# Optimization experiments

Measured on AMD Instinct MI355X. Metric: run time of the kernel, lower is better.

Reference implementation:

```python
import math
import jax, jax.numpy as jnp
from jax import lax

D_MODEL = 1024
BATCH = 8
SEQ = 4096
DEPTH = 4

CHUNK = 64
Q_BLOCK = 128
N_EVEN = (DEPTH + 1) // 2
N_ODD = DEPTH // 2
EPS = 1e-6

RET_HEADS = 4
RET_DK = 64
RET_DV = 128
ROPE_BASE = 10000.0

SSD_HEADS = 8
SSD_HEAD_DIM = 64
SSD_INNER = SSD_HEADS * SSD_HEAD_DIM
SSD_GROUPS = 2
SSD_STATE = 64
SSD_CONV = 4
SSD_CONV_DIM = SSD_INNER + 2 * SSD_GROUPS * SSD_STATE
SSD_NORM_GROUP = SSD_INNER // SSD_GROUPS

HG_HEADS = 4
HG_DK = 128
HG_DV = 128

FOX_HEADS = 4
FOX_DIM = 128

FFN_HIDDEN = -(-8 * D_MODEL // (3 * 256)) * 256

AB_SIZES = (RET_HEADS * RET_DK, RET_HEADS * RET_DK, RET_HEADS * RET_DV, RET_HEADS * RET_DV,
            SSD_INNER, SSD_CONV_DIM, SSD_HEADS)
AB_IN = sum(AB_SIZES)
AB_OUT = RET_HEADS * RET_DV + SSD_INNER
CD_SIZES = (HG_HEADS * HG_DK, HG_HEADS * HG_DK, HG_HEADS * HG_DV, HG_HEADS * HG_DV,
            FOX_HEADS * FOX_DIM, FOX_HEADS * FOX_DIM, FOX_HEADS * FOX_DIM, FOX_HEADS)
CD_IN = sum(CD_SIZES)
CD_OUT = HG_HEADS * HG_DV + FOX_HEADS * FOX_DIM


def rmsnorm(x, w):
    xf = x.astype(jnp.float32)
    y = xf * lax.rsqrt(jnp.mean(xf * xf, axis=-1, keepdims=True) + EPS)
    return (y * w.astype(jnp.float32)).astype(x.dtype)


def split_cols(h, sizes):
    offs, acc = [], 0
    for s in sizes[:-1]:
        acc += s
        offs.append(acc)
    return jnp.split(h, offs, axis=-1)


def to_heads(t, n):
    b, t_len, _ = t.shape
    return t.reshape(b, t_len, n, -1).transpose(0, 2, 1, 3)


def merge_heads(t):
    b, n, t_len, d = t.shape
    return t.transpose(0, 2, 1, 3).reshape(b, t_len, n * d)


def rotary_every_two(x):
    t_len, d = x.shape[2], x.shape[3]
    half = d // 2
    freqs = ROPE_BASE ** (-jnp.linspace(0.0, 1.0, half, dtype=jnp.float32))
    ang = jnp.arange(t_len, dtype=jnp.float32)[:, None] * freqs[None, :]
    cos, sin = jnp.cos(ang), jnp.sin(ang)
    xf = x.astype(jnp.float32).reshape(x.shape[:-1] + (half, 2))
    x1, x2 = xf[..., 0], xf[..., 1]
    out = jnp.stack([x1 * cos - x2 * sin, x1 * sin + x2 * cos], axis=-1)
    return out.reshape(x.shape).astype(x.dtype)


def chunk_recurrence(q, k, v, log_a):
    b_, h_, t_len, dk = q.shape
    dv = v.shape[-1]
    n_chunks = t_len // CHUNK
    per_channel = log_a.ndim == 4

    def to_chunks(a):
        return jnp.moveaxis(a.reshape(a.shape[:2] + (n_chunks, CHUNK) + a.shape[3:]), 2, 0)

    causal = jnp.tril(jnp.ones((CHUNK, CHUNK), dtype=bool))

    def step(state, inp):
        qi, ki, vi, li = inp
        cum = jnp.cumsum(li.astype(jnp.float32), axis=2)
        if per_channel:
            diff = cum[:, :, :, None, :] - cum[:, :, None, :, :]
            decay = jnp.exp(jnp.where(causal[:, :, None], diff, -jnp.inf))
            scores = jnp.einsum('bhid,bhjd,bhijd->bhij', qi, ki, decay)
            q_in = qi * jnp.exp(cum)
            k_out = ki * jnp.exp(cum[:, :, -1:] - cum)
            a_last = jnp.exp(cum[:, :, -1])[..., None]
        else:
            diff = cum[:, :, :, None] - cum[:, :, None, :]
            decay = jnp.exp(jnp.where(causal, diff, -jnp.inf))
            scores = jnp.einsum('bhid,bhjd->bhij', qi, ki) * decay
            q_in = qi * jnp.exp(cum)[..., None]
            k_out = ki * jnp.exp(cum[:, :, -1:] - cum)[..., None]
            a_last = jnp.exp(cum[:, :, -1])[..., None, None]
        out = (jnp.einsum('bhij,bhjv->bhiv', scores, vi)
               + jnp.einsum('bhid,bhdv->bhiv', q_in, state))
        state = a_last * state + jnp.einsum('bhjd,bhjv->bhdv', k_out, vi)
        return state, out

    state0 = jnp.zeros((b_, h_, dk, dv), jnp.float32)
    _, out = lax.scan(step, state0, (to_chunks(q), to_chunks(k), to_chunks(v), to_chunks(log_a)))
    return jnp.moveaxis(out, 0, 2).reshape(b_, h_, t_len, dv).astype(v.dtype)


def retention_mixer(rq, rk, rv, rg, gn_w):
    q = rotary_every_two(to_heads(rq, RET_HEADS))
    k = rotary_every_two(to_heads(rk, RET_HEADS)) * (RET_DK ** -0.5)
    v = to_heads(rv, RET_HEADS)
    log_gamma = jnp.log1p(-jnp.exp2(-5.0 - jnp.arange(RET_HEADS, dtype=jnp.float32)))
    log_a = jnp.broadcast_to(log_gamma[None, :, None], q.shape[:3])
    o = chunk_recurrence(q, k, v, log_a).astype(jnp.float32)
    mu = jnp.mean(o, axis=-1, keepdims=True)
    var = jnp.mean(jnp.square(o - mu), axis=-1, keepdims=True)
    o = (o - mu) * lax.rsqrt(var + EPS) * gn_w[:, None, :].astype(jnp.float32)
    return merge_heads(o).astype(rg.dtype) * jax.nn.silu(rg)


def ssd_mixer(z, xbc, dt_raw, conv_w, conv_b, dt_bias, a_log, d_skip, norm_w):
    xbc = lax.conv_general_dilated(xbc, conv_w[:, None, :], window_strides=(1,),
                                   padding=[(SSD_CONV - 1, 0)],
                                   dimension_numbers=('NWC', 'WIO', 'NWC'),
                                   feature_group_count=SSD_CONV_DIM)
    xbc = jax.nn.silu(xbc + conv_b)
    xs, bm, cm = split_cols(xbc, (SSD_INNER, SSD_GROUPS * SSD_STATE, SSD_GROUPS * SSD_STATE))
    v = to_heads(xs, SSD_HEADS)
    rep = SSD_HEADS // SSD_GROUPS
    bm = jnp.repeat(to_heads(bm, SSD_GROUPS), rep, axis=1)
    cm = jnp.repeat(to_heads(cm, SSD_GROUPS), rep, axis=1)
    dt = jax.nn.softplus(dt_raw.astype(jnp.float32) + dt_bias.astype(jnp.float32))
    dt = dt.transpose(0, 2, 1)
    log_a = dt * (-jnp.exp(a_log.astype(jnp.float32)))[None, :, None]
    y = chunk_recurrence(cm, bm * dt[..., None], v, log_a) + d_skip[None, :, None, None] * v
    y = merge_heads(y) * jax.nn.silu(z)
    b_, t_len, _ = y.shape
    yg = y.reshape(b_, t_len, SSD_GROUPS, SSD_NORM_GROUP)
    yg = rmsnorm(yg, jnp.ones((SSD_NORM_GROUP,), y.dtype)).reshape(b_, t_len, SSD_INNER)
    return yg * norm_w


def hgrn2_mixer(hq, hf, hi, hg, lower_bound, norm_w):
    q = to_heads(hq, HG_HEADS)
    zf = to_heads(hf, HG_HEADS).astype(jnp.float32)
    lb = lower_bound.reshape(HG_HEADS, 1, HG_DK)
    f = lb + (1.0 - lb) * jax.nn.sigmoid(zf)
    k = (1.0 - lb) * jax.nn.sigmoid(-zf)
    o = chunk_recurrence(q, k, to_heads(hi, HG_HEADS), jnp.log(f))
    o = rmsnorm(o, norm_w)
    return merge_heads(o) * jax.nn.silu(hg)


def fox_mixer(fq, fk, fv, f_raw, f_bias, qn_w, kn_w):
    q = rmsnorm(to_heads(fq, FOX_HEADS), qn_w)
    k = rmsnorm(to_heads(fk, FOX_HEADS), kn_w)
    v = to_heads(fv, FOX_HEADS)
    log_f = jax.nn.log_sigmoid(f_raw.astype(jnp.float32) + f_bias.astype(jnp.float32))
    cum_f = jnp.cumsum(log_f.transpose(0, 2, 1), axis=-1)
    scale = FOX_DIM ** -0.5
    t_len = q.shape[2]
    outs = []
    for start in range(0, t_len, Q_BLOCK):
        end = start + Q_BLOCK
        s = jnp.einsum('bhqd,bhkd->bhqk', q[:, :, start:end], k[:, :, :end]).astype(jnp.float32)
        s = s * scale + cum_f[:, :, start:end, None] - cum_f[:, :, None, :end]
        mask = (start + jnp.arange(Q_BLOCK))[:, None] >= jnp.arange(end)[None, :]
        p = jax.nn.softmax(jnp.where(mask, s, -jnp.inf), axis=-1)
        outs.append(jnp.einsum('bhqk,bhkd->bhqd', p.astype(v.dtype), v[:, :, :end]))
    return merge_heads(jnp.concatenate(outs, axis=2))


def swiglu(u, w_gate, w_up, w_down):
    return (jax.nn.silu(u @ w_gate) * (u @ w_up)) @ w_down


def setup_inputs(seed: int = 0) -> dict:
    key = jax.random.key(seed)
    ks = jax.random.split(key, 24)
    f32 = jnp.float32

    def nrm(k, shape, scale):
        return jax.random.normal(k, shape, f32) * scale

    def gain(k, shape):
        return 1.0 + 0.1 * jax.random.normal(k, shape, f32)

    dt0 = jnp.exp(jax.random.uniform(ks[12], (N_EVEN, SSD_HEADS), f32,
                                     math.log(1e-3), math.log(1e-1)))
    return {
        "x": nrm(ks[0], (BATCH, SEQ, D_MODEL), 1.0),
        "norm_mix": gain(ks[1], (DEPTH, D_MODEL)),
        "norm_ffn": gain(ks[2], (DEPTH, D_MODEL)),
        "ffn_w_gate": nrm(ks[3], (DEPTH, D_MODEL, FFN_HIDDEN), D_MODEL ** -0.5),
        "ffn_w_up": nrm(ks[4], (DEPTH, D_MODEL, FFN_HIDDEN), D_MODEL ** -0.5),
        "ffn_w_down": nrm(ks[5], (DEPTH, FFN_HIDDEN, D_MODEL), FFN_HIDDEN ** -0.5),
        "ab_w_in": nrm(ks[6], (N_EVEN, D_MODEL, AB_IN), D_MODEL ** -0.5),
        "ab_w_out": nrm(ks[7], (N_EVEN, AB_OUT, D_MODEL), AB_OUT ** -0.5),
        "ret_gn_w": gain(ks[8], (N_EVEN, RET_HEADS, RET_DV)),
        "ssd_conv_w": nrm(ks[9], (N_EVEN, SSD_CONV, SSD_CONV_DIM), SSD_CONV ** -0.5),
        "ssd_conv_b": nrm(ks[10], (N_EVEN, SSD_CONV_DIM), 0.02),
        "ssd_dt_bias": dt0 + jnp.log(-jnp.expm1(-dt0)),
        "ssd_a_log": jnp.log(jax.random.uniform(ks[11], (N_EVEN, SSD_HEADS), f32, 1.0, 16.0)),
        "ssd_d": gain(ks[13], (N_EVEN, SSD_HEADS)),
        "ssd_norm_w": gain(ks[14], (N_EVEN, SSD_INNER)),
        "cd_w_in": nrm(ks[15], (N_ODD, D_MODEL, CD_IN), D_MODEL ** -0.5),
        "cd_w_out": nrm(ks[16], (N_ODD, CD_OUT, D_MODEL), CD_OUT ** -0.5),
        "hg_lb_logits": nrm(ks[17], (N_ODD, HG_HEADS * HG_DK), 0.1),
        "hg_norm_w": gain(ks[18], (N_ODD, HG_DV)),
        "fox_f_bias": jax.random.uniform(ks[19], (N_ODD, FOX_HEADS), f32, 1.0, 5.0),
        "fox_q_norm_w": gain(ks[20], (N_ODD, FOX_DIM)),
        "fox_k_norm_w": gain(ks[21], (N_ODD, FOX_DIM)),
    }


def reference(x, norm_mix, norm_ffn, ffn_w_gate, ffn_w_up, ffn_w_down,
              ab_w_in, ab_w_out, ret_gn_w, ssd_conv_w, ssd_conv_b, ssd_dt_bias,
              ssd_a_log, ssd_d, ssd_norm_w, cd_w_in, cd_w_out, hg_lb_logits,
              hg_norm_w, fox_f_bias, fox_q_norm_w, fox_k_norm_w):
    lb_cum = jnp.cumsum(jax.nn.softmax(hg_lb_logits.astype(jnp.float32), axis=0), axis=0)
    lower_bounds = lb_cum - lb_cum[:1]

    h = x
    for layer in range(DEPTH):
        j = layer // 2
        u = rmsnorm(h, norm_mix[layer])
        if layer % 2 == 0:
            rq, rk, rv, rg, z, xbc, dt_raw = split_cols(u @ ab_w_in[j], AB_SIZES)
            y_ret = retention_mixer(rq, rk, rv, rg, ret_gn_w[j])
            y_ssd = ssd_mixer(z, xbc, dt_raw, ssd_conv_w[j], ssd_conv_b[j], ssd_dt_bias[j],
                              ssd_a_log[j], ssd_d[j], ssd_norm_w[j])
            h = h + jnp.concatenate([y_ret, y_ssd], axis=-1) @ ab_w_out[j]
        else:
            hq, hf, hi, hg, fq, fk, fv, f_raw = split_cols(u @ cd_w_in[j], CD_SIZES)
            y_hg = hgrn2_mixer(hq, hf, hi, hg, lower_bounds[j], hg_norm_w[j])
            y_fox = fox_mixer(fq, fk, fv, f_raw, fox_f_bias[j], fox_q_norm_w[j], fox_k_norm_w[j])
            h = h + jnp.concatenate([y_hg, y_fox], axis=-1) @ cd_w_out[j]
        u = rmsnorm(h, norm_ffn[layer])
        h = h + swiglu(u, ffn_w_gate[layer], ffn_w_up[layer], ffn_w_down[layer])
    return h
```

## Files before the change

### kernel.hip

```cpp
#include <hip/hip_runtime.h>
#include <hip/hip_cooperative_groups.h>
#include <cstdio>
#include <cstdint>
#include <cmath>
namespace cg = cooperative_groups;
#ifndef RU_STAGE
#define RU_STAGE 1
#endif
#ifndef RU_G
#define RU_G 1
#endif
#ifndef RU_O
#define RU_O 1
#endif
#ifndef RU_FIN
#define RU_FIN 1
#endif
__device__ __forceinline__ int tid_fresh() { int t = threadIdx.x; asm volatile("" : "+v"(t)); return t; }
__device__ __forceinline__ int bid_fresh() { int t = blockIdx.x; asm volatile("" : "+s"(t)); return t; }
__device__ __forceinline__ int gdim_fresh() { int t = gridDim.x; asm volatile("" : "+s"(t)); return t; }
namespace pg8 {
#define PG8_LAS __attribute__((address_space(3)))
typedef unsigned short bf16_t;
typedef short bf16x8 __attribute__((ext_vector_type(8)));
typedef float f32x4 __attribute__((ext_vector_type(4)));
typedef unsigned u32x4 __attribute__((ext_vector_type(4)));
constexpr int BM = 256, BK = 64, HALF = 128, HTB = HALF * BK * 2  , STAGE_BYTES = 8 * HTB, NXCD = 8, WGM = 4;

__host__ __device__ __forceinline__ int lds_byte(int r, int c) { const int st = (r >> 4) * 2 + (c >> 5), rr = r & 15, cc = c & 31, ob = rr * 64 + cc * 2; return st * 1024 + (ob ^ (((ob >> 9) & 1) << 5)); }
__host__ __device__ __forceinline__ void stage_rc(int b, int& R, int& C) { const int st = b / 1024, sb = b % 1024, swz = sb ^ (((sb >> 9) & 1) << 5); R = (st >> 1) * 16 + swz / 64; C = (st & 1) * 32 + (swz % 64) / 2; }
__host__ __device__ __forceinline__ int perm32(int rho) { const int n = rho >> 4, i = rho & 15; return 8 * (i >> 2) + 4 * n + (i & 3); }

struct Unit { int pm, pn; };
struct Gemm { const bf16_t* A; const bf16_t* Bt; int M, N, K; };

struct StaticOrder {
    int nM, nN, nwg, G, c;
    __host__ __device__ void init(int M, int N, int G_, int c_) { nM = M / BM; nN = N / BM; nwg = nM * nN; G = G_; c = c_; }
    __host__ __device__ bool next(int i, Unit& u) const {
        const long L = (long)i * G + c; if (L >= nwg) return false;
        int wgid = (int)L; { const int q = nwg / NXCD, r = nwg % NXCD, xcd = wgid % NXCD, off = wgid / NXCD; wgid = (xcd < r ? xcd * (q + 1) : r * (q + 1) + (xcd - r) * q) + off; }
        const int nig = WGM * nN, gid = wgid / nig, fm = gid * WGM, gsz = (nM - fm) < WGM ? (nM - fm) : WGM;
        u.pm = fm + ((wgid % nig) % gsz); u.pn = (wgid % nig) / gsz; return true;
    }
    __device__ __forceinline__ void a_ready(const Unit&) const {}
    __device__ __forceinline__ void done(const Unit&) const {}
};

__device__ __forceinline__ unsigned cvt_pk_bf16(float lo, float hi) { unsigned r; asm volatile("v_cvt_pk_bf16_f32 %0, %1, %2" : "=v"(r) : "v"(lo), "v"(hi)); return r; }
typedef float f32x2 __attribute__((ext_vector_type(2)));
__device__ __forceinline__ f32x2 gelu_pk(f32x2 v) {
    const f32x2 av = __builtin_elementwise_abs(v), d = av * 0.2316418882f + 1.0f;
    f32x2 t; t.x = __builtin_amdgcn_rcpf(d.x); t.y = __builtin_amdgcn_rcpf(d.y);
    f32x2 q = t * 0.5307027145f + (-0.7265760135f); q = q * t + 0.7107068705f; q = q * t + (-0.142248368f); q = q * t + 0.127414796f; q = q * t;
    const f32x2 s = (v * v) * (-0.72134752044f);
    f32x2 e; e.x = __builtin_amdgcn_exp2f(s.x); e.y = __builtin_amdgcn_exp2f(s.y);
    const f32x2 m = v * (q * e), r = v - m;
    f32x2 o; o.x = v.x < 0.f ? m.x : r.x; o.y = v.y < 0.f ? m.y : r.y; return o;
}

template <int ACT  > struct EpiBf16 {
    static constexpr bool PERM = true, AFTER_DRAIN = false; static_assert(ACT == 0 || ACT == 1, "EpiBf16: ACT is 0 (none) or 1 (gelu_pk)");
    bf16_t* O; int ldc; const float* bias; int split_cols; size_t split_stride; float scale0;
    __device__ __forceinline__ void operator()(const f32x4 (&acc)[2][2][4][2], const Unit& u, int wr, int wc, int fr, int fq) const {
        const int row0 = u.pm * BM + wr * 64 + fr; int colt = u.pn * BM; bf16_t* base = O;
        float sc = 1.f; if (split_cols) { const int t = colt / split_cols; base += (size_t)t * split_stride; colt -= t * split_cols; if (t == 0) sc = scale0; }
        const int col0 = colt + wc * 32 + 8 * fq, bcol0 = u.pn * BM + wc * 32 + 8 * fq;
        f32x4 bv[2][2];
#pragma unroll
        for (int bj = 0; bj < 2; ++bj)
#pragma unroll
            for (int n = 0; n < 2; ++n) bv[bj][n] = bias ? *(const f32x4*)(bias + bcol0 + bj * HALF + 4 * n) : (f32x4){0.f, 0.f, 0.f, 0.f};
#pragma unroll
        for (int ai = 0; ai < 2; ++ai)
#pragma unroll
            for (int m = 0; m < 4; ++m) { bf16_t* rowp = base + (size_t)(row0 + ai * HALF + m * 16) * ldc + col0;
#pragma unroll
                for (int bj = 0; bj < 2; ++bj) { f32x4 v0 = acc[ai][bj][m][0] + bv[bj][0], v1 = acc[ai][bj][m][1] + bv[bj][1];
                    if (ACT == 1) { f32x2 a = gelu_pk((f32x2){v0[0], v0[1]}), b = gelu_pk((f32x2){v0[2], v0[3]}), c = gelu_pk((f32x2){v1[0], v1[1]}), d = gelu_pk((f32x2){v1[2], v1[3]});
                        v0 = (f32x4){a.x, a.y, b.x, b.y}; v1 = (f32x4){c.x, c.y, d.x, d.y}; }
                    v0 = v0 * sc; v1 = v1 * sc; u32x4 w; w.x = cvt_pk_bf16(v0[0], v0[1]); w.y = cvt_pk_bf16(v0[2], v0[3]); w.z = cvt_pk_bf16(v1[0], v1[1]); w.w = cvt_pk_bf16(v1[2], v1[3]);
                    *(u32x4*)(rowp + bj * HALF) = w; } }
    }
};

template <class Epi, class Sched, bool ALIGN_EPI = false, bool SP2 = false>
__device__ __forceinline__ void gemm_phase(PG8_LAS unsigned char* lds, const Gemm g, const Sched& S, const Epi& E) {
    const int tid = tid_fresh(), wid = __builtin_amdgcn_readfirstlane(tid >> 6), lane = tid & 63, wr = wid >> 2, wc = wid & 3, fr = lane & 15, fq = lane >> 4;
    const int K = g.K, nt = K / BK;
    unsigned voffA[2], voffB[2];
#pragma unroll
    for (int i = 0; i < 2; ++i) { int R, C; stage_rc(tid * 16 + i * 8192, R, C); const int Rb = Epi::PERM ? ((R & ~31) + perm32(R & 31)) : R;
        voffA[i] = (unsigned)(R * K + C) * 2u; voffB[i] = (unsigned)(Rb * K + C) * 2u; }
    const size_t kstep = (size_t)(BK * 2);
    const size_t hstep = (size_t)HALF * K * 2;
    const size_t tstep = 2 * hstep;
    const unsigned ldsw = (unsigned)wid * 1024u;
    const int aoff = lds_byte(wr * 64 + fr, fq * 8), boff = lds_byte(wc * 32 + fr, fq * 8);
#define PG8_SA(b, h) (((b) * 2 + (h)) * HTB)
#define PG8_SB(b, h) ((4 + (b) * 2 + (h)) * HTB)
#define PG8_STAGE(bufoff, gbase, voff) do { _Pragma("unroll") for (int _i = 0; _i < 2; ++_i) \
        __builtin_amdgcn_global_load_lds((const unsigned*)((const char*)(gbase) + (voff)[_i]), (PG8_LAS unsigned*)(lds + (bufoff) + ldsw + _i * 8192), 16, 0, 0); } while (0)
#define PG8_LDA(dst, b, h) do { _Pragma("unroll") for (int m = 0; m < 4; ++m) _Pragma("unroll") for (int k = 0; k < 2; ++k) dst[m][k] = *(const PG8_LAS bf16x8*)(lds + PG8_SA(b, h) + aoff + m * 2048 + k * 1024); } while (0)
#define PG8_LDB(dst, b, h) do { _Pragma("unroll") for (int n = 0; n < 2; ++n) _Pragma("unroll") for (int k = 0; k < 2; ++k) dst[n][k] = *(const PG8_LAS bf16x8*)(lds + PG8_SB(b, h) + boff + n * 2048 + k * 1024); } while (0)
#define PG8_MMA(ai, bj, At, Bt) do { __builtin_amdgcn_s_setprio(1); _Pragma("unroll") for (int m = 0; m < 4; ++m) _Pragma("unroll") for (int n = 0; n < 2; ++n) _Pragma("unroll") for (int k = 0; k < 2; ++k) \
        acc[ai][bj][m][n] = __builtin_amdgcn_mfma_f32_16x16x32_bf16(Bt[n][k], At[m][k], acc[ai][bj][m][n], 0, 0, 0); __builtin_amdgcn_s_setprio(0); } while (0)
#define PG8_WAIT_V(n) asm volatile("s_waitcnt vmcnt(" #n ")" ::: "memory")
#define PG8_WAIT_L(n) asm volatile("s_waitcnt lgkmcnt(" #n ")" ::: "memory")
#define PG8_BAR __builtin_amdgcn_s_barrier()
#define PG8_SCHED __builtin_amdgcn_sched_barrier(0)
// ... 1276 lines not shown
                    sacc = __builtin_amdgcn_mfma_f32_32x32x16_bf16(af, bfr, sacc, 0, 0, 0); }
                bf16* dp = DS + (size_t)c * (DV * 64) + (32 * svb + l31) * 64 + 32 * sdb + 4 * hi;
#pragma unroll
                for (int g4 = 0; g4 < 4; ++g4) { u32x2 w; w.x = pk2(sacc[4 * g4], sacc[4 * g4 + 1]); w.y = pk2(sacc[4 * g4 + 2], sacc[4 * g4 + 3]); *(u32x2*)(dp + 8 * g4) = w; }
            }
            LBAR();
        } else {
            unsigned rg[4]; u32x4 rgA, rgB;
            if (MODE == 0) { const bf16* gp = BIG + BIGX((size_t)b * T_ + c * 64 + (tid >> 3), 1024 + h * 128 + (tid & 7) * 16); rgA = *(const u32x4*)gp; rgB = *(const u32x4*)(gp + 8);
            } else {
#pragma unroll
                for (int k = 0; k < 4; ++k) { const int idx = tid + 512 * k; rg[k] = *(const unsigned*)(BIG + BIGX((size_t)b * T_ + c * 64 + (idx >> 5), 1536 + h * 64 + 2 * (idx & 31))); }
            }
            for (int rg_ = 0; rg_ < RU_G; ++rg_) {
            if (wave < 3) {
                const int jb = (wave == 2) ? 1 : 0, ib = (wave == 0) ? 0 : 1;
                f32x16 acc;
#pragma unroll
                for (int r = 0; r < 16; ++r) acc[r] = 0.f;
#pragma unroll
                for (int s = 0; s < 4; ++s) { const bf16x8_t af = *(const bf16x8_t*)(lds + OFF_KN + (32 * jb + l31) * RS + (16 * s + 8 * hi) * 2), bfr = *(const bf16x8_t*)(lds + OFF_QN + (32 * ib + l31) * RS + (16 * s + 8 * hi) * 2);
                    acc = __builtin_amdgcn_mfma_f32_32x32x16_bf16(af, bfr, acc, 0, 0, 0); }
                const int i = 32 * ib + l31; const float cum_i = (MODE == 1) ? cumL[i] : 0.f;
#pragma unroll
                for (int g4 = 0; g4 < 4; ++g4) { const int j0 = 32 * jb + 8 * g4 + 4 * hi; float v[4];
                    f32x4 cj = (f32x4){0.f, 0.f, 0.f, 0.f}; if (MODE == 1) cj = *(const f32x4*)(cumL + j0);
#pragma unroll
                    for (int e = 0; e < 4; ++e) { const int jj = j0 + e; const float ex = (MODE == 0) ? (float)(i - jj) * lg2gamma : (cum_i - cj[e]) * LOG2E;
                        v[e] = (jj <= i) ? acc[4 * g4 + e] * __builtin_amdgcn_exp2f(ex) : 0.f; }
                    u32x2 w; w.x = pk2(v[0], v[1]); w.y = pk2(v[2], v[3]);
                    *(u32x2*)(lds + OFF_P + i * RS + j0 * 2) = w; }
            }
            LBAR();
            }
            for (int ro_ = 0; ro_ < RU_O; ++ro_) {
            if (MODE == 0 || wave < 4) {
                const int ib = wave & 1, vb = (wave >> 1) & 3;
                f32x16 acc;
#pragma unroll
                for (int r = 0; r < 16; ++r) acc[r] = 0.f;
#pragma unroll
                for (int s = 0; s < 4; ++s) { const bf16x8_t af = *(const bf16x8_t*)(lds + OFF_P + (32 * ib + l31) * RS + (16 * s + 8 * hi) * 2), bfr = *(const bf16x8_t*)(lds + OFF_VT + (32 * vb + l31) * RS + (((2 * s + hi) ^ ((l31 >> 3) & 7) ^ ((4 * vb) & 7)) * 16));
                    acc = __builtin_amdgcn_mfma_f32_32x32x16_bf16(af, bfr, acc, 0, 0, 0); }
#pragma unroll
                for (int s = 0; s < 4; ++s) { const bf16x8_t af = *(const bf16x8_t*)(lds + OFF_QT + (32 * ib + l31) * RS + (16 * s + 8 * hi) * 2), bfr = *(const bf16x8_t*)(lds + OFF_ST + (32 * vb + l31) * RS + (16 * s + 8 * hi) * 2);
                    acc = __builtin_amdgcn_mfma_f32_32x32x16_bf16(af, bfr, acc, 0, 0, 0); }
                if (MODE == 1) {
#pragma unroll
                    for (int g4 = 0; g4 < 4; ++g4) { const u32x2 xv = *(const u32x2*)(lds + OFF_VT + (32 * vb + l31) * RS + (((4 * ib + g4) ^ ((l31 >> 3) & 7) ^ ((4 * vb) & 7)) * 16) + 8 * hi);
                        acc[4 * g4] += Dh * bflo(xv.x); acc[4 * g4 + 1] += Dh * bfhi(xv.x); acc[4 * g4 + 2] += Dh * bflo(xv.y); acc[4 * g4 + 3] += Dh * bfhi(xv.y); }
                }
#pragma unroll
                for (int r = 0; r < 16; ++r) *(float*)(lds + OFF_OB + (32 * ib + crow16(r, hi)) * OBS + (32 * vb + l31) * 4) = acc[r];
            }
            LBAR();
            }
            for (int rf_ = 0; rf_ < RU_FIN; ++rf_) {
            if (MODE == 0) {
                const int i = tid >> 3, part = tid & 7; const size_t row = (size_t)b * T_ + c * 64 + i;
                float o[16]; float sm = 0.f, sq = 0.f;
#pragma unroll
                for (int q4 = 0; q4 < 4; ++q4) { const f32x4 v = *(const f32x4*)(lds + OFF_OB + i * OBS + part * 64 + q4 * 16);
                    o[4 * q4] = v.x; o[4 * q4 + 1] = v.y; o[4 * q4 + 2] = v.z; o[4 * q4 + 3] = v.w; sm += (v.x + v.y) + (v.z + v.w); sq += (v.x * v.x + v.y * v.y) + (v.z * v.z + v.w * v.w); }
                sm += __shfl_xor(sm, 1); sq += __shfl_xor(sq, 1); sm += __shfl_xor(sm, 2); sq += __shfl_xor(sq, 2); sm += __shfl_xor(sm, 4); sq += __shfl_xor(sq, 4);
                const float mean = sm * (1.f / 128.f); const float rs = rsqrtf(fmaxf(sq * (1.f / 128.f) - mean * mean, 0.f) + EPS_);
                u32x4 w0, w1;
#pragma unroll
                for (int e = 0; e < 4; ++e) { w0[e] = pk2((o[2 * e] - mean) * rs * gw[2 * e] * siluf(bflo(rgA[e])), (o[2 * e + 1] - mean) * rs * gw[2 * e + 1] * siluf(bfhi(rgA[e])));
                    w1[e] = pk2((o[8 + 2 * e] - mean) * rs * gw[8 + 2 * e] * siluf(bflo(rgB[e])), (o[8 + 2 * e + 1] - mean) * rs * gw[8 + 2 * e + 1] * siluf(bfhi(rgB[e]))); }
                *(u32x4*)(Y + row * D_ + h * 128 + part * 16) = w0; *(u32x4*)(Y + row * D_ + h * 128 + part * 16 + 8) = w1;
            } else {
#pragma unroll
                for (int k = 0; k < 4; ++k) { const int idx = tid + 512 * k, i = idx >> 5, p = 2 * (idx & 31); const size_t row = (size_t)b * T_ + c * 64 + i;
                    const f32x2_t y = *(const f32x2_t*)(lds + OFF_OB + i * OBS + p * 4);
                    *(unsigned*)(TMP + row * 512 + h * 64 + p) = pk2(y.x * siluf(bflo(rg[k])), y.y * siluf(bfhi(rg[k]))); }
            }
            }
        }
    }
#undef SP_LOAD
    __syncthreads();
}

template <int MODE>
__device__ __forceinline__ void scalar_scan(ArgsP a) {
    constexpr int E2 = (MODE == 0 ? 128 : 64) * 64 / 2;
    constexpr int NS = MODE == 0 ? 32 : 64;
    unsigned* DS = (unsigned*)(a->ws + WS_ST + (MODE == 0 ? ST_DSRET : ST_DSSSD));
    const float* ALS = (const float*)(a->ws + WS_ST + ST_ALSSD);
    for (int it = bid_fresh() * 512 + tid_fresh(); it < NS * E2; it += gdim_fresh() * 512) {
        const int s = it / E2, e = it % E2;
        unsigned* p = DS + (size_t)s * 64 * E2 + e;
        float al = 1.f; if (MODE == 0) { const int h = s & 3; const float gamma = 1.f - exp2f(-5.f - (float)h); al = exp2f(64.f * log2f(gamma)); }
        float r0 = 0.f, r1 = 0.f;
        unsigned wn[8]; float an[8];
#pragma unroll
        for (int k = 0; k < 8; ++k) { wn[k] = p[(size_t)k * E2]; an[k] = (MODE == 0) ? al : ALS[s * 64 + k]; }
        for (int c0 = 0; c0 < 64; c0 += 8) {
            unsigned w[8]; float av[8];
#pragma unroll
            for (int k = 0; k < 8; ++k) { w[k] = wn[k]; av[k] = an[k]; }
            if (c0 + 8 < 64) {
#pragma unroll
                for (int k = 0; k < 8; ++k) { wn[k] = p[(size_t)(c0 + 8 + k) * E2]; an[k] = (MODE == 0) ? al : ALS[s * 64 + c0 + 8 + k]; } }
#pragma unroll
            for (int k = 0; k < 8; ++k) { p[(size_t)(c0 + k) * E2] = pk2(r0, r1); r0 = av[k] * r0 + bflo(w[k]); r1 = av[k] * r1 + bfhi(w[k]); }
        }
    }
}

template <int PASS  >
__device__ __forceinline__ void hg_pass(ArgsP a, int j, int bh, int c0, int c1, unsigned char* lds) {
    constexpr int RS = 144, RW = 272;
    constexpr int OFF_QX = 0, OFF_KV = 17408, OFF_OB = 0  , OFF_QT = 43520, OFF_KOT = 60928, OFF_VT = 79360, OFF_P = 97792, OFF_ST = 107008, OFF_AL = 141824;
    constexpr int OBS = 528;
    const int tid = tid_fresh(), lane = tid & 63, wave = tid >> 6, l31 = lane & 31, hi = lane >> 5;
    const int b = bh >> 2, h = bh & 3;
    const bf16* BIG = (const bf16*)(a->ws + WS_BIG); bf16* Y = (bf16*)(a->ws + WS_UY);
    bf16* DS = (bf16*)(a->ws + WS_ST + ST_DSHG) + (size_t)bh * 64 * 16384;
    float* ALG = (float*)(a->ws + WS_ST + ST_ALHG) + (size_t)bh * 64 * 128;
    const float* nw = a->in[18] + j * 128;
    const int c8 = wave * 2 + hi, tseg = l31;
    float lbv[8];
#pragma unroll
    for (int e = 0; e < 8; ++e) { lbv[e] = 0.f; if (j == 1) { const float l0 = a->in[17][h * 128 + c8 * 8 + e], l1 = a->in[17][512 + h * 128 + c8 * 8 + e]; lbv[e] = 1.f / (1.f + expf(l0 - l1)); } }
    float gw[16];
#pragma unroll
    for (int e = 0; e < 16; ++e) gw[e] = (PASS == 1) ? nw[(tid & 7) * 16 + e] : 0.f;
    __syncthreads();
    if (PASS == 1) { for (int i = tid; i < 9216 / 4; i += 512) ((unsigned*)(lds + OFF_P))[i] = 0u; }
    u32x4 rz[2], rq[2], rv[2], rs[4];
#define HP_LOAD(c) do { _Pragma("unroll") for (int rr = 0; rr < 2; ++rr) { const size_t row = (size_t)b * T_ + (c) * 64 + 2 * tseg + rr; \
        if (PASS == 1) rq[rr] = *(const u32x4*)(BIG + BIGX(row, h * 128 + c8 * 8)); rz[rr] = *(const u32x4*)(BIG + BIGX(row, 512 + h * 128 + c8 * 8)); rv[rr] = *(const u32x4*)(BIG + BIGX(row, 1024 + h * 128 + c8 * 8)); } \
        if (PASS == 1) { const bf16* sp = DS + (size_t)(c) * 16384; _Pragma("unroll") for (int k = 0; k < 4; ++k) rs[k] = *(const u32x4*)(sp + (tid + 512 * k) * 8); } } while (0)
    HP_LOAD(c0);
    __syncthreads();
    for (int c = c0; c < c1; ++c) {
        {
            float lf[2][8], kk[2][8], qv[2][8], cum[2][8];
#pragma unroll
            for (int rr = 0; rr < 2; ++rr)
#pragma unroll
                for (int e = 0; e < 4; ++e) {
                    const float z0 = fmaxf(bflo(rz[rr][e]), -60.f), z1 = fmaxf(bfhi(rz[rr][e]), -60.f);
                    const float e0 = __builtin_amdgcn_exp2f(-1.4426950408889634f * z0), e1 = __builtin_amdgcn_exp2f(-1.4426950408889634f * z1);
                    const float s0 = __builtin_amdgcn_rcpf(1.f + e0), s1 = __builtin_amdgcn_rcpf(1.f + e1);
                    const float f0 = lbv[2 * e] + (1.f - lbv[2 * e]) * s0, f1 = lbv[2 * e + 1] + (1.f - lbv[2 * e + 1]) * s1;
                    lf[rr][2 * e] = __logf(f0); lf[rr][2 * e + 1] = __logf(f1);
                    kk[rr][2 * e] = (1.f - lbv[2 * e]) * (e0 * s0); kk[rr][2 * e + 1] = (1.f - lbv[2 * e + 1]) * (e1 * s1);
                    if (PASS == 1) { qv[rr][2 * e] = bflo(rq[rr][e]); qv[rr][2 * e + 1] = bfhi(rq[rr][e]); } }
            float ref1[8], clast[8];
#pragma unroll
            for (int e = 0; e < 8; ++e) {
                float s = lf[0][e] + lf[1][e];
#pragma unroll
                for (int o = 1; o < 32; o <<= 1) { const float n = __shfl_up(s, o, 32); if (tseg >= o) s += n; }
                cum[1][e] = s; cum[0][e] = s - lf[1][e];
                ref1[e] = __shfl(s, 15, 32); clast[e] = __shfl(s, 31, 32); }
            const bool blk1 = tseg >= 16;
            if (PASS == 1) {
#pragma unroll
                for (int rr = 0; rr < 2; ++rr) { const int t = 2 * tseg + rr;
                    float qx[8], qt[8], k0[8], k1[8];
#pragma unroll
                    for (int e = 0; e < 8; ++e) { const float cm = cum[rr][e]; const float rf = blk1 ? ref1[e] : 0.f;
                        qx[e] = qv[rr][e] * __expf(cm - rf); qt[e] = qv[rr][e] * __expf(cm);
// ... 99 lines not shown
        unsigned wn[8]; f32x2_t an[8];
#pragma unroll
        for (int k = 0; k < 8; ++k) { wn[k] = p[(size_t)k * E2]; an[k] = *(const f32x2_t*)(al + k * 128); }
        for (int c0 = 0; c0 < 64; c0 += 8) {
            unsigned w[8]; f32x2_t av[8];
#pragma unroll
            for (int k = 0; k < 8; ++k) { w[k] = wn[k]; av[k] = an[k]; }
            if (c0 + 8 < 64) {
#pragma unroll
                for (int k = 0; k < 8; ++k) { wn[k] = p[(size_t)(c0 + 8 + k) * E2]; an[k] = *(const f32x2_t*)(al + (c0 + 8 + k) * 128); } }
#pragma unroll
            for (int k = 0; k < 8; ++k) { p[(size_t)(c0 + k) * E2] = pk2(r0, r1); r0 = av[k].x * r0 + bflo(w[k]); r1 = av[k].y * r1 + bfhi(w[k]); }
        }
    }
}

#ifndef REP_PROLOGUE
#define REP_PROLOGUE 1
#endif
#ifndef REP_NORM
#define REP_NORM 1
#endif
#ifndef REP_INPROJ
#define REP_INPROJ 1
#endif
#ifndef REP_EVENMIX
#define REP_EVENMIX 1
#endif
#ifndef REP_ODDMIX
#define REP_ODDMIX 1
#endif
#ifndef REP_SYNC
#define REP_SYNC 1
#endif
#ifndef REP_FOX
#define REP_FOX 1
#endif
#ifndef REP_UP
#define REP_UP 1
#endif
__global__ void __launch_bounds__(512, 2) fwd_kernel(Args a_unused) {
    extern __shared__ __attribute__((aligned(16))) unsigned char lds[];
    cg::grid_group grid = cg::this_grid();
    PG8_LAS unsigned char* lds3 = (PG8_LAS unsigned char*)lds;
    volatile int* s_nextp = (volatile int*)(lds + 141 * 1024);
    volatile LAS unsigned* xmisc = (volatile LAS unsigned*)((LAS unsigned char*)lds + 145920);
    if (tid_fresh() < 2) xmisc[tid_fresh()] = 0u;
    __syncthreads();
    { ArgsP a = fresh_args(); (void)xcd_barrier_post((unsigned*)(a->ws + WS_CTL) + 4096, xmisc); }
#define XSYNC() do { ArgsP a_ = fresh_args(); XcdBarrier xb_; xb_.bar = (unsigned*)(a_->ws + WS_CTL) + 4096; xb_.x = xb_xcc_id(); xb_.st = (volatile LAS unsigned*)((LAS unsigned char*)lds + 145920); xcd_barrier(xb_); } while (0)

    for (int rep = 0; rep < REP_PROLOGUE; ++rep) { { ArgsP a = fresh_args(); prologue(a, lds); }
    XSYNC(); }
    { ArgsP a = fresh_args(); if (a->ws == nullptr) grid.sync(); }

#pragma unroll 1
    for (int L = 0; L < 4; ++L) {
        const int j = L >> 1; const bool even = (L & 1) == 0;
        for (int rep = 0; rep < REP_NORM; ++rep) {
        { ArgsP a = fresh_args(); unsigned char* ws = a->ws;
          const float* Wg = even ? a->in[6] + (size_t)j * D_ * AB_LD : a->in[15] + (size_t)j * D_ * CD_LD; const int ldw = even ? AB_LD : CD_LD, goff = even ? AB_N : CD_N, ng = even ? 8 : 4;
          if (L == 0) norm_phase<false, true>(a->in[0], a->in[1] + L * D_, (bf16*)(ws + WS_UY), Wg, ldw, goff, ng, (float*)(ws + WS_GATE), (float*)(ws + WS_RSTD1), lds);
          else        norm_phase<true, false>(a->out, a->in[1] + L * D_, nullptr, Wg, ldw, goff, ng, (float*)(ws + WS_GATE), (float*)(ws + WS_RSTD1), lds); }
        XSYNC(); }
        for (int rep = 0; rep < REP_INPROJ; ++rep) {
        { const int bx = bid_fresh(); if (!even && bx < 32) { ArgsP a = fresh_args(); cumf_seq(a, j, bx, lds); } }
#ifndef NO_INPROJ
        if (even) { ArgsP a = fresh_args(); unsigned char* ws = a->ws;
            pg8::Gemm g{(L == 0) ? (const bf16*)(ws + WS_UY) : (const bf16*)a->out, (const bf16*)(ws + WS_WABIN) + (size_t)j * AB_N * D_, M_, AB_N, D_}; pg8::StaticOrder S; S.init(M_, AB_N, gdim_fresh(), bid_fresh());
            pg8::EpiBf16BlkR E{(bf16*)(ws + WS_BIG), M_, (const float*)(ws + WS_RSTD1)};
            pg8::gemm_phase<pg8::EpiBf16BlkR, pg8::StaticOrder, true, true>(lds3, g, S, E);
        } else { ArgsP a = fresh_args(); unsigned char* ws = a->ws;
            pg8::Gemm g{(const bf16*)a->out, (const bf16*)(ws + WS_WCDIN) + (size_t)j * CD_N * D_, M_, CD_N, D_}; pg8::StaticOrder S; S.init(M_, CD_N, gdim_fresh(), bid_fresh());
            pg8::EpiBf16BlkR E{(bf16*)(ws + WS_BIG), M_, (const float*)(ws + WS_RSTD1)};
            pg8::gemm_phase<pg8::EpiBf16BlkR, pg8::StaticOrder, true, true>(lds3, g, S, E);
        }
#endif
        XSYNC(); }
        if (even) {
          for (int rep = 0; rep < REP_EVENMIX; ++rep) {
            if (rep) XSYNC();
#define EVEN_PASS(PASS) do { ArgsP a = fresh_args(); const int G_ = gdim_fresh(), bx = bid_fresh(); const int perr = (2048 + G_ - 1) / G_, pers = (4096 + G_ - 1) / G_;     \
              { int u = bx * perr; const int end = min(u + perr, 2048); while (u < end) { const int bh = u >> 6, ce = min(end, (bh + 1) * 64); scalar_pass<0, PASS>(a, j, bh, u & 63, ce - bh * 64, lds); u = ce; } } \
              { int u = bx * pers; const int end = min(u + pers, 4096); while (u < end) { const int bh = u >> 6, ce = min(end, (bh + 1) * 64); scalar_pass<1, PASS>(a, j, bh, u & 63, ce - bh * 64, lds); u = ce; } } } while (0)
            EVEN_PASS(0);
            XSYNC();
            { ArgsP a = fresh_args(); scalar_scan<0>(a); scalar_scan<1>(a); }
            XSYNC();
            EVEN_PASS(1);
            XSYNC();
            { ArgsP a = fresh_args(); ssd_norm_phase(a, j); }
          }
        } else {
          for (int rep = 0; rep < REP_ODDMIX; ++rep) {
            if (rep) XSYNC();
#define HG_PASS(PASS) do { ArgsP a = fresh_args(); const int G_ = gdim_fresh(), bx = bid_fresh(); const int per = (2048 + G_ - 1) / G_; int u = bx * per; const int end = min(u + per, 2048); \
              while (u < end) { const int bh = u >> 6, ce = min(end, (bh + 1) * 64); hg_pass<PASS>(a, j, bh, u & 63, ce - bh * 64, lds); u = ce; } } while (0)
            if (rep == 0) { { ArgsP a = fresh_args(); fox_prep(a, j, lds); } }
            HG_PASS(0);
            XSYNC();
            { ArgsP a = fresh_args(); hg_scan(a); }
            for (int rf = 0; rf < REP_FOX; ++rf) { ArgsP a = fresh_args(); unsigned* ctl = (unsigned*)(a->ws + WS_CTL) + 64 * 8 * rf;
              for (;;) {
                __syncthreads();
                if (tid_fresh() == 0) *s_nextp = (int)atomicAdd(ctl + 64 * (1 + L + 4 * rep), 1u);
                __syncthreads();
                const int u = *s_nextp;
                if (u >= 512) break;
                fox_unit2(a, u & 31, 15 - (u >> 5), lds);
              } }
            XSYNC();
            HG_PASS(1);
          }
        }
        for (int rep = 0; rep < REP_SYNC; ++rep) XSYNC();
#ifndef NO_OUTPROJ
        { ArgsP a = fresh_args(); unsigned char* ws = a->ws;
            const bf16* Wt = even ? (const bf16*)(ws + WS_WABOUT) + (size_t)j * D_ * D_ : (const bf16*)(ws + WS_WCDOUT) + (size_t)j * D_ * D_;
            pg8::Gemm g{(const bf16*)(ws + WS_UY), Wt, M_, D_, D_}; pg8::StaticOrder S; S.init(M_, D_, gdim_fresh(), bid_fresh());
            if (L == 0) { pg8::EpiResidT<false, true> E{a->in[0], a->out, D_, (float*)(ws + WS_RSP)}; pg8::gemm_phase<pg8::EpiResidT<false, true>, pg8::StaticOrder, true, true>(lds3, g, S, E); }
            else { pg8::EpiResidT<true, true> E{a->out, (L == 3) ? (void*)(ws + WS_ST) : (void*)a->out, D_, (float*)(ws + WS_RSP)}; pg8::gemm_phase<pg8::EpiResidT<true, true>, pg8::StaticOrder, true, true>(lds3, g, S, E); }
        }
#endif
        XSYNC();
        { ArgsP a = fresh_args(); rstd_phase(a); }
        XSYNC();
        for (int rep = 0; rep < REP_UP; ++rep) {
#ifndef NO_UP
        { ArgsP a = fresh_args(); unsigned char* ws = a->ws;
            pg8::Gemm g{(L == 3) ? (const bf16*)(ws + WS_ST) : (const bf16*)a->out, (const bf16*)(ws + WS_WGU) + (size_t)L * 2 * FF_ * D_, M_, 2 * FF_, D_}; pg8::StaticOrder S; S.init(M_, 2 * FF_, gdim_fresh(), bid_fresh());
            pg8::EpiSwigluR E{(bf16*)(ws + WS_BIG), FF_, (const float*)(ws + WS_RSTD)};
            pg8::gemm_phase<pg8::EpiSwigluR, pg8::StaticOrder, true, true>(lds3, g, S, E);
        }
#endif
        XSYNC(); }
#ifndef NO_DOWN
        { ArgsP a = fresh_args(); unsigned char* ws = a->ws;
            pg8::Gemm g{(const bf16*)(ws + WS_BIG), (const bf16*)(ws + WS_WDN) + (size_t)L * D_ * FF_, M_, D_, FF_}; pg8::StaticOrder S; S.init(M_, D_, gdim_fresh(), bid_fresh());
            if (L == 3) { pg8::EpiResidT<true, false> E{ws + WS_ST, a->out, D_, nullptr}; pg8::gemm_phase<pg8::EpiResidT<true, false>, pg8::StaticOrder, true, true>(lds3, g, S, E); }
            else { pg8::EpiResidT<true, true> E{a->out, a->out, D_, nullptr}; pg8::gemm_phase<pg8::EpiResidT<true, true>, pg8::StaticOrder, true, true>(lds3, g, S, E); }
        }
#endif
        XSYNC();
    }
}

extern "C" void kernel_launch(void* const* d_in, const int* in_sizes, int n_in, void* d_out, int out_size, void* d_ws, size_t ws_size, hipStream_t stream) {
    static int grid = 0;
    if (grid == 0) {
        if (n_in != 22 || ws_size < WS_END) { fprintf(stderr, "kernel_launch: unexpected n_in %d / ws %zu\n", n_in, ws_size); grid = -1; return; }
        int dev = 0, cus = 0, per_cu = 0;
        (void)hipGetDevice(&dev); (void)hipDeviceGetAttribute(&cus, hipDeviceAttributeMultiprocessorCount, dev);
        (void)hipFuncSetAttribute((const void*)fwd_kernel, hipFuncAttributeMaxDynamicSharedMemorySize, LDS_BYTES);
        (void)hipOccupancyMaxActiveBlocksPerMultiprocessor(&per_cu, (const void*)fwd_kernel, 512, LDS_BYTES);
        (void)hipGetLastError();
        if (per_cu < 1) per_cu = 1;
        grid = cus * per_cu;
        fprintf(stderr, "kernel_launch: cus %d per_cu %d grid %d\n", cus, per_cu, grid);
    }
    if (grid < 0) return;
    (void)hipMemsetAsync((char*)d_ws + WS_CTL, 0, 65536, stream);
    Args a{};
    for (int i = 0; i < 22; ++i) a.in[i] = (const float*)d_in[i];
    a.out = (float*)d_out; a.ws = (unsigned char*)d_ws;
    void* args[] = {&a};
    hipError_t e = hipLaunchCooperativeKernel((const void*)fwd_kernel, dim3(grid), dim3(512), args, LDS_BYTES, stream);
    if (e != hipSuccess) fprintf(stderr, "cooperative launch failed: %s (grid %d)\n", hipGetErrorString(e), grid);
// ... 2 lines not shown
```

Baseline: 4.866 ms.

## Process SSD state pass in chunk pairs with MFMA and widen GEMM group size

Adds a specialized SSD pass-A routine that handles two chunks at once. It computes the causal conv, SiLU, decay cumsum and chunk-state outer product with 32x32x16 bf16 MFMA, and prefetches the next chunk pair's inputs while the current pair computes. Odd leftover chunks fall back to the old scalar pass. Separately, the GEMM workgroup grouping factor is doubled, which changes tile rasterization and L2 reuse for the projection GEMMs.

```diff
diff --git a/kernel.hip b/kernel.hip
--- a/kernel.hip
+++ b/kernel.hip
@@ -25,7 +25,7 @@
 typedef short bf16x8 __attribute__((ext_vector_type(8)));
 typedef float f32x4 __attribute__((ext_vector_type(4)));
 typedef unsigned u32x4 __attribute__((ext_vector_type(4)));
-constexpr int BM = 256, BK = 64, HALF = 128, HTB = HALF * BK * 2  , STAGE_BYTES = 8 * HTB, NXCD = 8, WGM = 4;
+constexpr int BM = 256, BK = 64, HALF = 128, HTB = HALF * BK * 2  , STAGE_BYTES = 8 * HTB, NXCD = 8, WGM = 8;
 
 __host__ __device__ __forceinline__ int lds_byte(int r, int c) { const int st = (r >> 4) * 2 + (c >> 5), rr = r & 15, cc = c & 31, ob = rr * 64 + cc * 2; return st * 1024 + (ob ^ (((ob >> 9) & 1) << 5)); }
 __host__ __device__ __forceinline__ void stage_rc(int b, int& R, int& C) { const int st = b / 1024, sb = b % 1024, swz = sb ^ (((sb >> 9) & 1) << 5); R = (st >> 1) * 16 + swz / 64; C = (st & 1) * 32 + (swz % 64) / 2; }
@@ -1468,6 +1468,74 @@
     __syncthreads();
 }
 
+__device__ __forceinline__ void ssd_passA2(ArgsP a, int j, int bh, int c0, int c1, unsigned char* lds) {
+    constexpr int RS = 144;
+    constexpr int OFF_KOT = 0, OFF_VT = 18432, OFF_TAB = 36864;
+    const int tid = tid_fresh(), lane = tid & 63, wave = tid >> 6, l31 = lane & 31, hi = lane >> 5;
+    const int b = bh >> 3, h = bh & 7, g = h >> 2;
+    const bf16* BIG = (const bf16*)(a->ws + WS_BIG); const float* GATE = (const float*)(a->ws + WS_GATE);
+    bf16* DS = (bf16*)(a->ws + WS_ST + ST_DSSSD) + (size_t)bh * 64 * 4096;
+    float* ALS = (float*)(a->ws + WS_ST + ST_ALSSD) + bh * 64;
+    const float dtb = a->in[11][j * 8 + h], Aneg = -expf(a->in[12][j * 8 + h]);
+    float* tab = (float*)(lds + OFF_TAB);
+    const int st = tid >> 3, sc8 = lane & 7; const int tsw = (st ^ (sc8 << 3)) * 2;
+    __syncthreads();
+    {
+        const float* cw = a->in[9] + j * 4 * 768; const float* cb = a->in[10] + j * 768;
+        for (int i = tid; i < 2 * 8 * 5 * 8; i += 512) { const int e = i & 7, w = (i >> 3) % 5, c8 = (i / 40) & 7, which = i / 320;
+            const int col = (which == 0 ? h * 64 : 512 + g * 64) + c8 * 8 + e;
+            tab[i] = (w < 4) ? cw[w * 768 + col] : cb[col]; }
+    }
+    u32x4 rx[2][2][4]; float rgate[2];
+#define A2_LOAD(c, q) do { _Pragma("unroll") for (int wh = 0; wh < 2; ++wh) { const int col = (wh == 0 ? h * 64 : 512 + g * 64) + sc8 * 8; \
+            _Pragma("unroll") for (int w = 0; w < 4; ++w) { const int tt = (c) * 64 + st - 3 + w; \
+                rx[q][wh][w] = (tt >= 0) ? *(const u32x4*)(BIG + BIGX((size_t)b * T_ + tt, 2048 + col)) : (u32x4){0u, 0u, 0u, 0u}; } } \
+        rgate[q] = GATE[((size_t)b * T_ + (c) * 64 + lane) * 8 + h]; } while (0)
+    A2_LOAD(c0, 0); A2_LOAD(c0 + 1, 1);
+    __syncthreads();
+    for (int c = c0; c < c1; c += 2) {
+#pragma unroll
+        for (int q = 0; q < 2; ++q) {
+            const float dtv = softplusf(rgate[q] + dtb); float cumv = dtv * Aneg;
+#pragma unroll
+            for (int o = 1; o < 64; o <<= 1) { const float n = __shfl_up(cumv, o); if (lane >= o) cumv += n; }
+            const float cum_t = __shfl(cumv, st), dt_t = __shfl(dtv, st), cum_last = __shfl(cumv, 63);
+            if (wave == 0 && lane == 63) ALS[c + q] = __expf(cumv);
+            float val[2][8];
+#pragma unroll
+            for (int wh = 0; wh < 2; ++wh) { const float* tb = tab + (wh * 8 + sc8) * 40;
+#pragma unroll
+                for (int e = 0; e < 8; ++e) val[wh][e] = tb[32 + e];
+#pragma unroll
+                for (int w = 0; w < 4; ++w)
+#pragma unroll
+                    for (int e = 0; e < 4; ++e) { val[wh][2 * e] += tb[w * 8 + 2 * e] * bflo(rx[q][wh][w][e]); val[wh][2 * e + 1] += tb[w * 8 + 2 * e + 1] * bfhi(rx[q][wh][w][e]); }
+#pragma unroll
+                for (int e = 0; e < 8; ++e) val[wh][e] = siluf(val[wh][e]); }
+            const float eo = dt_t * __expf(cum_last - cum_t);
+#pragma unroll
+            for (int e = 0; e < 8; ++e) { *(bf16*)(lds + OFF_KOT + q * 9216 + (sc8 * 8 + e) * RS + tsw) = (bf16)f2bf(val[1][e] * eo); *(bf16*)(lds + OFF_VT + q * 9216 + (sc8 * 8 + e) * RS + tsw) = (bf16)f2bf(val[0][e]); }
+        }
+        LBAR();
+        if (c + 2 < c1) { A2_LOAD(c + 2, 0); A2_LOAD(c + 3, 1); }
+        {
+            const int q = wave >> 2, sdb = wave & 1, svb = (wave >> 1) & 1; const int swz = (l31 >> 3) & 7;
+            f32x16 sacc;
+#pragma unroll
+            for (int r = 0; r < 16; ++r) sacc[r] = 0.f;
+#pragma unroll
+            for (int s = 0; s < 4; ++s) { const bf16x8_t af = *(const bf16x8_t*)(lds + OFF_KOT + q * 9216 + (32 * sdb + l31) * RS + (((2 * s + hi) ^ swz ^ ((4 * sdb) & 7)) * 16)), bfr = *(const bf16x8_t*)(lds + OFF_VT + q * 9216 + (32 * svb + l31) * RS + (((2 * s + hi) ^ swz ^ ((4 * svb) & 7)) * 16));
+                sacc = __builtin_amdgcn_mfma_f32_32x32x16_bf16(af, bfr, sacc, 0, 0, 0); }
+            bf16* dp = DS + (size_t)(c + q) * 4096 + (32 * svb + l31) * 64 + 32 * sdb + 4 * hi;
+#pragma unroll
+            for (int g4 = 0; g4 < 4; ++g4) { u32x2 w; w.x = pk2(sacc[4 * g4], sacc[4 * g4 + 1]); w.y = pk2(sacc[4 * g4 + 2], sacc[4 * g4 + 3]); *(u32x2*)(dp + 8 * g4) = w; }
+        }
+        LBAR();
+    }
+#undef A2_LOAD
+    __syncthreads();
+}
+
 template <int MODE>
 __device__ __forceinline__ void scalar_scan(ArgsP a) {
     constexpr int E2 = (MODE == 0 ? 128 : 64) * 64 / 2;
@@ -1733,7 +1801,9 @@
             if (rep) XSYNC();
 #define EVEN_PASS(PASS) do { ArgsP a = fresh_args(); const int G_ = gdim_fresh(), bx = bid_fresh(); const int perr = (2048 + G_ - 1) / G_, pers = (4096 + G_ - 1) / G_;     \
               { int u = bx * perr; const int end = min(u + perr, 2048); while (u < end) { const int bh = u >> 6, ce = min(end, (bh + 1) * 64); scalar_pass<0, PASS>(a, j, bh, u & 63, ce - bh * 64, lds); u = ce; } } \
-              { int u = bx * pers; const int end = min(u + pers, 4096); while (u < end) { const int bh = u >> 6, ce = min(end, (bh + 1) * 64); scalar_pass<1, PASS>(a, j, bh, u & 63, ce - bh * 64, lds); u = ce; } } } while (0)
+              { int u = bx * pers; const int end = min(u + pers, 4096); while (u < end) { const int bh = u >> 6, ce = min(end, (bh + 1) * 64); int cb_ = u & 63; const int ce_ = ce - bh * 64; \
+                  if (PASS == 0) { if ((ce_ - cb_) & 1) { scalar_pass<1, 0>(a, j, bh, cb_, cb_ + 1, lds); ++cb_; } if (cb_ < ce_) ssd_passA2(a, j, bh, cb_, ce_, lds); } \
+                  else scalar_pass<1, 1>(a, j, bh, cb_, ce_, lds); u = ce; } } } while (0)
             EVEN_PASS(0);
             XSYNC();
             { ArgsP a = fresh_args(); scalar_scan<0>(a); scalar_scan<1>(a); }
```

After: 4.840 ms. Within noise of the previous version (-0.5%).
